# Kernel tuning notes

Hardware: AMD Instinct MI355X
Metric: run time of the kernel (lower is better)

## Reference

```python
"""Hybrid decoder layer (Griffin-style parallel gated merge of two token mixers, wrapped in a Conformer macaron FFN pair).

Per layer (pre-RMSNorm, plain residual adds):
  x = x + 1/2 * SwiGLU_1(RMSNorm(x))
  x = x + Mixer(RMSNorm(x))
  x = x + 1/2 * SwiGLU_2(RMSNorm(x))
then a final RMSNorm.
Mixer: one combined input projection whose columns are partitioned into
  [attn q | attn k | attn v | mLSTM q | mLSTM k | mLSTM v | mLSTM o | mLSTM i | mLSTM f | gate A | gate B]
  branch A: causal sliding-window (128) grouped-query attention with rotary and learned per-head sinks, banded 128-blocks
  branch B: chunkwise-parallel mLSTM matrix memory (exp input gate, sigmoid forget gate, max stabiliser), causal short conv on q/k, per-head norm, output gate
  each branch projected to D_MODEL, merged by per-channel sigmoid gates, then one output projection.
Input x: (BATCH, SEQ, D_MODEL) float32. Output: (BATCH, SEQ, D_MODEL).
"""
import jax, jax.numpy as jnp
from jax import lax
import numpy as np

D_MODEL = 1024
BATCH = 4
SEQ = 8192
DEPTH = 1

ATT_HEADS = 16
ATT_KV_HEADS = 4
ATT_HEAD_DIM = 64
ATT_WINDOW = 128
ATT_BLOCK = 128
ROPE_THETA = 10000.0
MLSTM_HEADS = 4
MLSTM_V_DIM = D_MODEL // MLSTM_HEADS
MLSTM_QK_DIM = MLSTM_V_DIM // 2
MLSTM_CHUNK = 128
MLSTM_CONV = 4
D_FF = 2816
RMS_EPS = 1e-5

ATT_Q_W = ATT_HEADS * ATT_HEAD_DIM
ATT_KV_W = ATT_KV_HEADS * ATT_HEAD_DIM
ML_QK_W = MLSTM_HEADS * MLSTM_QK_DIM
ML_V_W = MLSTM_HEADS * MLSTM_V_DIM
SPLITS = (ATT_Q_W, ATT_KV_W, ATT_KV_W, ML_QK_W, ML_QK_W, ML_V_W, ML_V_W,
          MLSTM_HEADS, MLSTM_HEADS, D_MODEL, D_MODEL)
IN_PROJ_W = sum(SPLITS)


def rms_norm(x, g):
    xf = x.astype(jnp.float32)
    y = xf * lax.rsqrt(jnp.mean(xf * xf, axis=-1, keepdims=True) + RMS_EPS)
    return (y * g.astype(jnp.float32)).astype(x.dtype)


def swiglu(h, w_gate, w_up, w_down):
    return (jax.nn.silu(h @ w_gate) * (h @ w_up)) @ w_down


def rope(x):
    half = x.shape[-1] // 2
    pos = jnp.arange(x.shape[1], dtype=jnp.float32)
    inv_freq = ROPE_THETA ** (-jnp.arange(half, dtype=jnp.float32) / half)
    ang = pos[:, None] * inv_freq[None, :]
    cos = jnp.cos(ang)[None, :, None, :]
    sin = jnp.sin(ang)[None, :, None, :]
    xf = x.astype(jnp.float32)
    x1, x2 = xf[..., :half], xf[..., half:]
    return jnp.concatenate([x1 * cos - x2 * sin, x2 * cos + x1 * sin], axis=-1).astype(x.dtype)


def sliding_window_attention(q, k, v, sinks):
    B, S = q.shape[0], q.shape[1]
    nb = S // ATT_BLOCK
    G = ATT_HEADS // ATT_KV_HEADS
    qb = q.reshape(B, nb, ATT_BLOCK, ATT_KV_HEADS, G, ATT_HEAD_DIM)

    def with_prev(t):
        tb = t.reshape(B, nb, ATT_BLOCK, ATT_KV_HEADS, ATT_HEAD_DIM)
        prev = jnp.pad(tb[:, :-1], ((0, 0), (1, 0), (0, 0), (0, 0), (0, 0)))
        return jnp.concatenate([prev, tb], axis=2)

    kb, vb = with_prev(k), with_prev(v)
    scores = jnp.einsum('bnqhgd,bnkhd->bnhgqk', qb, kb,
                        preferred_element_type=jnp.float32) * (ATT_HEAD_DIM ** -0.5)
    qi = jnp.arange(ATT_BLOCK)[:, None]
    kj = jnp.arange(2 * ATT_BLOCK)[None, :]
    rel = qi + ATT_BLOCK - kj
    band = (rel >= 0) & (rel < ATT_WINDOW)
    key_pos = jnp.arange(nb)[:, None, None] * ATT_BLOCK + kj[None] - ATT_BLOCK
    mask = band[None] & (key_pos >= 0)
    scores = jnp.where(mask[None, :, None, None], scores, -jnp.inf)
    sink = sinks.astype(jnp.float32).reshape(ATT_KV_HEADS, G)[None, None, :, :, None, None]
    m = jnp.maximum(scores.max(axis=-1, keepdims=True), sink)
    p = jnp.exp(scores - m)
    denom = p.sum(axis=-1, keepdims=True) + jnp.exp(sink - m)
    p = (p / denom).astype(v.dtype)
    out = jnp.einsum('bnhgqk,bnkhd->bnqhgd', p, vb)
    return out.reshape(B, S, ATT_Q_W)


def causal_depthwise_conv(x, w, b):
    K, C = w.shape
    y = lax.conv_general_dilated(x, w[:, None, :].astype(x.dtype), window_strides=(1,),
                                 padding=[(K - 1, 0)],
                                 dimension_numbers=('NWC', 'WIO', 'NWC'),
                                 feature_group_count=C)
    return y + b


def mlstm_chunkwise(q, k, v, i_pre, f_pre):
    B, S, H, Dk = q.shape
    Dv = v.shape[-1]
    L = MLSTM_CHUNK
    nc = S // L
    f32 = jnp.float32

    def chunks(t):
        return jnp.moveaxis(t.astype(f32).reshape(B, nc, L, H, -1), 3, 1)

    qc = chunks(q)
    kc = chunks(k) * (Dk ** -0.5)
    vc = chunks(v)
    ig = jnp.moveaxis(i_pre.astype(f32).reshape(B, nc, L, H), 3, 1)
    logf = jax.nn.log_sigmoid(jnp.moveaxis(f_pre.astype(f32).reshape(B, nc, L, H), 3, 1))
    b = jnp.cumsum(logf, axis=-1)
    b_end = b[..., -1]

    w_end = b_end[..., None] - b + ig
    m_loc = w_end.max(axis=-1)
    a = jnp.exp(w_end - m_loc[..., None])
    dC = jnp.einsum('bhclv,bhcld->bhcvd', a[..., None] * vc, kc)
    dn = jnp.einsum('bhcl,bhcld->bhcd', a, kc)

    def step(carry, inp):
        C, n, m = carry
        dC_c, dn_c, m_loc_c, b_end_c = inp
        m_new = jnp.maximum(b_end_c + m, m_loc_c)
        s_old = jnp.exp(b_end_c + m - m_new)
        s_new = jnp.exp(m_loc_c - m_new)
        C_new = s_old[..., None, None] * C + s_new[..., None, None] * dC_c
        n_new = s_old[..., None] * n + s_new[..., None] * dn_c
        return (C_new, n_new, m_new), (C, n, m)

    init = (jnp.zeros((B, H, Dv, Dk), f32), jnp.zeros((B, H, Dk), f32), jnp.zeros((B, H), f32))
    xs = (jnp.moveaxis(dC, 2, 0), jnp.moveaxis(dn, 2, 0),
          jnp.moveaxis(m_loc, 2, 0), jnp.moveaxis(b_end, 2, 0))
    _, (C_prev, n_prev, m_prev) = lax.scan(step, init, xs)
    C_prev = jnp.moveaxis(C_prev, 0, 2)
    n_prev = jnp.moveaxis(n_prev, 0, 2)
    m_prev = jnp.moveaxis(m_prev, 0, 2)

    causal = jnp.tril(jnp.ones((L, L), dtype=bool))
    log_d = jnp.where(causal, b[..., :, None] - b[..., None, :] + ig[..., None, :], -jnp.inf)
    log_inter = b + m_prev[..., None]
    m_t = jnp.maximum(log_d.max(axis=-1), log_inter)
    s = jnp.einsum('bhcld,bhcsd->bhcls', qc, kc) * jnp.exp(log_d - m_t[..., None])
    inter = jnp.exp(log_inter - m_t)
    num = (jnp.einsum('bhcls,bhcsv->bhclv', s, vc)
           + inter[..., None] * jnp.einsum('bhcld,bhcvd->bhclv', qc, C_prev))
    den = s.sum(axis=-1) + inter * jnp.einsum('bhcld,bhcd->bhcl', qc, n_prev)
    h = num / jnp.maximum(jnp.abs(den), jnp.exp(-m_t))[..., None]
    return jnp.moveaxis(h, 1, 3).reshape(B, S, H * Dv).astype(q.dtype)


def hybrid_mixer(h, w_in, b_i, b_f, attn_sinks, conv_w, conv_b, head_norm,
                 w_att, w_mlstm, w_out):
    B, S, _ = h.shape
    z = h @ w_in
    idx = np.cumsum(SPLITS)[:-1].tolist()
    q_a, k_a, v_a, q_m, k_m, v_m, o_m, i_m, f_m, g_a, g_m = jnp.split(z, idx, axis=-1)

    q_a = rope(q_a.reshape(B, S, ATT_HEADS, ATT_HEAD_DIM))
    k_a = rope(k_a.reshape(B, S, ATT_KV_HEADS, ATT_HEAD_DIM))
    v_a = v_a.reshape(B, S, ATT_KV_HEADS, ATT_HEAD_DIM)
    y_a = sliding_window_attention(q_a, k_a, v_a, attn_sinks) @ w_att

    qk = jax.nn.silu(causal_depthwise_conv(jnp.concatenate([q_m, k_m], axis=-1), conv_w, conv_b))
    q_m, k_m = qk[..., :ML_QK_W], qk[..., ML_QK_W:]
    h_m = mlstm_chunkwise(q_m.reshape(B, S, MLSTM_HEADS, MLSTM_QK_DIM),
                          k_m.reshape(B, S, MLSTM_HEADS, MLSTM_QK_DIM),
                          v_m.reshape(B, S, MLSTM_HEADS, MLSTM_V_DIM),
                          i_m + b_i, f_m + b_f)
    h_m = rms_norm(h_m.reshape(B, S, MLSTM_HEADS, MLSTM_V_DIM),
                   head_norm.reshape(MLSTM_HEADS, MLSTM_V_DIM)).reshape(B, S, ML_V_W)
    y_m = (jax.nn.sigmoid(o_m) * h_m) @ w_mlstm

    y = jax.nn.sigmoid(g_a) * y_a + jax.nn.sigmoid(g_m) * y_m
    return y @ w_out


def setup_inputs(seed: int = 0) -> dict:
    key = jax.random.key(seed)
    ks = jax.random.split(key, 24)
    f32 = jnp.float32

    def nrm(k, shape, scale):
        return jax.random.normal(k, shape, f32) * scale

    def gain(k, shape):
        return 1.0 + 0.02 * jax.random.normal(k, shape, f32)

    L = DEPTH
    return {
        "x": jax.random.normal(ks[0], (BATCH, SEQ, D_MODEL), f32),
        "ffn1_norm": gain(ks[1], (L, D_MODEL)),
        "ffn1_w_gate": nrm(ks[2], (L, D_MODEL, D_FF), D_MODEL ** -0.5),
        "ffn1_w_up": nrm(ks[3], (L, D_MODEL, D_FF), D_MODEL ** -0.5),
        "ffn1_w_down": nrm(ks[4], (L, D_FF, D_MODEL), D_FF ** -0.5),
        "mix_norm": gain(ks[5], (L, D_MODEL)),
        "w_in": nrm(ks[6], (L, D_MODEL, IN_PROJ_W), D_MODEL ** -0.5),
        "b_i": nrm(ks[7], (L, MLSTM_HEADS), 0.1),
        "b_f": jnp.linspace(3.0, 6.0, MLSTM_HEADS, dtype=f32)[None, :] + nrm(ks[8], (L, MLSTM_HEADS), 0.1),
        "attn_sinks": nrm(ks[9], (L, ATT_HEADS), 1.0),
        "conv_w": nrm(ks[10], (L, MLSTM_CONV, 2 * ML_QK_W), MLSTM_CONV ** -0.5),
        "conv_b": nrm(ks[11], (L, 2 * ML_QK_W), 0.01),
        "head_norm": gain(ks[12], (L, ML_V_W)),
        "w_att": nrm(ks[13], (L, ATT_Q_W, D_MODEL), ATT_Q_W ** -0.5),
        "w_mlstm": nrm(ks[14], (L, ML_V_W, D_MODEL), ML_V_W ** -0.5),
        "w_out": nrm(ks[15], (L, D_MODEL, D_MODEL), D_MODEL ** -0.5),
        "ffn2_norm": gain(ks[16], (L, D_MODEL)),
        "ffn2_w_gate": nrm(ks[17], (L, D_MODEL, D_FF), D_MODEL ** -0.5),
        "ffn2_w_up": nrm(ks[18], (L, D_MODEL, D_FF), D_MODEL ** -0.5),
        "ffn2_w_down": nrm(ks[19], (L, D_FF, D_MODEL), D_FF ** -0.5),
        "final_norm": gain(ks[20], (D_MODEL,)),
    }


def reference(x, ffn1_norm, ffn1_w_gate, ffn1_w_up, ffn1_w_down, mix_norm, w_in, b_i, b_f,
              attn_sinks, conv_w, conv_b, head_norm, w_att, w_mlstm, w_out,
              ffn2_norm, ffn2_w_gate, ffn2_w_up, ffn2_w_down, final_norm):
    for l in range(DEPTH):
        x = x + 0.5 * swiglu(rms_norm(x, ffn1_norm[l]), ffn1_w_gate[l], ffn1_w_up[l], ffn1_w_down[l])
        x = x + hybrid_mixer(rms_norm(x, mix_norm[l]), w_in[l], b_i[l], b_f[l], attn_sinks[l],
                             conv_w[l], conv_b[l], head_norm[l], w_att[l], w_mlstm[l], w_out[l])
        x = x + 0.5 * swiglu(rms_norm(x, ffn2_norm[l]), ffn2_w_gate[l], ffn2_w_up[l], ffn2_w_down[l])
    return rms_norm(x, final_norm)
```

## Files before the change

### kernel.hip

```cpp
#include <hip/hip_runtime.h>
#include <hip/hip_cooperative_groups.h>
#include <cstdio>
#include <cstdint>
#include <cmath>
namespace cg = cooperative_groups;

#ifndef MK_PER_PHASE_LAUNCH
#define MK_PER_PHASE_LAUNCH 0
#endif

namespace pg8 {
#define PG8_LAS __attribute__((address_space(3)))
typedef unsigned short bf16_t;
typedef short bf16x8 __attribute__((ext_vector_type(8)));
typedef float f32x4 __attribute__((ext_vector_type(4)));
typedef unsigned u32x4 __attribute__((ext_vector_type(4)));
constexpr int BM = 256, BK = 64, HALF = 128, HTB = HALF * BK * 2, STAGE_BYTES = 8 * HTB, NXCD = 8, WGM = 8;

__host__ __device__ __forceinline__ int lds_byte(int r, int c) { const int st = (r >> 4) * 2 + (c >> 5), rr = r & 15, cc = c & 31, ob = rr * 64 + cc * 2; return st * 1024 + (ob ^ (((ob >> 9) & 1) << 5)); }
__host__ __device__ __forceinline__ void stage_rc(int b, int& R, int& C) { const int st = b / 1024, sb = b % 1024, swz = sb ^ (((sb >> 9) & 1) << 5); R = (st >> 1) * 16 + swz / 64; C = (st & 1) * 32 + (swz % 64) / 2; }
__host__ __device__ __forceinline__ int perm32(int rho) { const int n = rho >> 4, i = rho & 15; return 8 * (i >> 2) + 4 * n + (i & 3); }

struct Unit { int pm, pn, kind; };
struct Gemm { const bf16_t* A0; const bf16_t* A1; const bf16_t* B0; const bf16_t* B1; int lda, K; };
// ... 55 lines not shown
struct EpiResid {
    const float* base; float* out; int ldc; float alpha;
    __device__ __forceinline__ bool operator()(f32x4 (&acc)[2][2][4][2], const Unit& u, int wr, int wc, int fr, int fq) const {
        const int row0 = u.pm * BM + wr * 64 + fr, col0 = u.pn * BM + wc * 32 + 8 * fq;
#pragma unroll
        for (int ai = 0; ai < 2; ++ai)
#pragma unroll
            for (int m = 0; m < 4; ++m) { const size_t off = (size_t)(row0 + ai * HALF + m * 16) * ldc + col0;
#pragma unroll
                for (int bj = 0; bj < 2; ++bj)
#pragma unroll
                    for (int n = 0; n < 2; ++n) { const f32x4 b = *(const f32x4*)(base + off + bj * HALF + 4 * n); *(f32x4*)(out + off + bj * HALF + 4 * n) = b + acc[ai][bj][m][n] * alpha; } }
        return true;
    }
};
struct EpiMix {
    const bf16_t* Z; bf16_t* Y; int ldz; int cga, cgm;
    __device__ __forceinline__ bool operator()(f32x4 (&acc)[2][2][4][2], const Unit& u, int wr, int wc, int fr, int fq) const {
        const int row0 = u.pm * BM + wr * 64 + fr, col0 = u.pn * BM + wc * 32 + 8 * fq;
#pragma unroll
        for (int ai = 0; ai < 2; ++ai)
#pragma unroll
            for (int m = 0; m < 4; ++m) { const size_t off = (size_t)(row0 + ai * HALF + m * 16) * ldz + col0;
#pragma unroll
                for (int bj = 0; bj < 2; ++bj) {
                    const u32x4 gm = *(const u32x4*)(Z + off + cgm + bj * HALF);
                    float dm[8] = {sigmoid_den(bf_lo(gm.x)), sigmoid_den(bf_hi(gm.x)), sigmoid_den(bf_lo(gm.y)), sigmoid_den(bf_hi(gm.y)), sigmoid_den(bf_lo(gm.z)), sigmoid_den(bf_hi(gm.z)), sigmoid_den(bf_lo(gm.w)), sigmoid_den(bf_hi(gm.w))};
                    if (u.kind == 0) {
                        const u32x4 ga = *(const u32x4*)(Z + off + cga + bj * HALF);
                        float da[8] = {sigmoid_den(bf_lo(ga.x)), sigmoid_den(bf_hi(ga.x)), sigmoid_den(bf_lo(ga.y)), sigmoid_den(bf_hi(ga.y)), sigmoid_den(bf_lo(ga.z)), sigmoid_den(bf_hi(ga.z)), sigmoid_den(bf_lo(ga.w)), sigmoid_den(bf_hi(ga.w))};
#pragma unroll
                        for (int n = 0; n < 2; ++n)
#pragma unroll
                            for (int e = 0; e < 4; ++e) acc[ai][bj][m][n][e] *= dm[4 * n + e] * __builtin_amdgcn_rcpf(da[4 * n + e]);
                    } else {
                        float r[8];
#pragma unroll
                        for (int n = 0; n < 2; ++n)
#pragma unroll
                            for (int e = 0; e < 4; ++e) r[4 * n + e] = acc[ai][bj][m][n][e] * __builtin_amdgcn_rcpf(dm[4 * n + e]);
                        u32x4 w; w.x = cvt_pk_bf16(r[0], r[1]); w.y = cvt_pk_bf16(r[2], r[3]); w.z = cvt_pk_bf16(r[4], r[5]); w.w = cvt_pk_bf16(r[6], r[7]);
                        *(u32x4*)(Y + off + bj * HALF) = w;
                    }
                } }
        return u.kind != 0;
    }
};

template <class Epi, class Sched>
__device__ __forceinline__ void gemm_phase(PG8_LAS unsigned char* lds, const Gemm g, const Sched& S, const Epi& E) {
    const int tid = threadIdx.x, wid = __builtin_amdgcn_readfirstlane(tid >> 6), lane = tid & 63, wr = wid >> 2, wc = wid & 3, fr = lane & 15, fq = lane >> 4;
    const int K = g.K, nt = K / BK, lda = g.lda;
    unsigned voffA[2], voffB[2];
#pragma unroll
    for (int i = 0; i < 2; ++i) { int R, C; stage_rc(tid * 16 + i * 8192, R, C); const int Rb = (R & ~31) + perm32(R & 31);
// ... 75 lines not shown
#undef PG8_LDB
#undef PG8_MMA
#undef PG8_WAIT_V
#undef PG8_WAIT_L
#undef PG8_BAR
#undef PG8_SCHED
}
}

typedef unsigned short bf16;
typedef float f32x4 __attribute__((ext_vector_type(4)));
typedef unsigned u32x4 __attribute__((ext_vector_type(4)));
typedef unsigned u32x2 __attribute__((ext_vector_type(2)));
#define LAS __attribute__((address_space(3)))

constexpr int BATCH = 4, SEQ = 8192, T = BATCH * SEQ, D = 1024, FF = 2816, NGU = 2 * FF, ZP = 6656, INW = 6664;
constexpr int ZQA = 0, ZKA = 1024, ZVA = 1280, ZQM = 1536, ZKM = 2048, ZVM = 2560, ZOM = 3584, ZGA = 4608, ZGM = 5632;
constexpr float RMS_EPS = 1e-5f;
constexpr size_t MiB = (size_t)1 << 20;
constexpr size_t WS_WA = 0, WS_WP = 17 * MiB, WS_ROPE = 23 * MiB, WS_GATE = 25 * MiB, WS_MISC = 26 * MiB, WS_HA = 28 * MiB, WS_Z = 92 * MiB, WS_END = 508 * MiB;
constexpr size_t WA_GU = 0, WA_DN = 11 * MiB;
constexpr int LDS_BYTES = 147456;
constexpr int NPHASE = 14;

struct Args {
    const float* in[21]; float* out; unsigned char* ws; float inv_freq[32]; int ph_lo, ph_hi;
};

__device__ __forceinline__ unsigned f2bf(float f) { unsigned u = __builtin_bit_cast(unsigned, f); return (u + 0x7fffu + ((u >> 16) & 1u)) >> 16; }
__device__ __forceinline__ unsigned pk2(float lo, float hi) { return f2bf(lo) | (f2bf(hi) << 16); }
__device__ __forceinline__ float bf2f(bf16 b) { return __uint_as_float((unsigned)b << 16); }
__device__ __forceinline__ float wave_sum(float v) {
#pragma unroll
    for (int o = 1; o < 64; o <<= 1) v += __shfl_xor(v, o);
    return v;
}

__device__ __forceinline__ void transpose_item(const float* W, int pitch, int src_col0, int K, bf16* WT, int dst_row0, int k0, LAS float* scr, int lane) {
    typedef float f32x2v __attribute__((ext_vector_type(2)));
#pragma unroll 8
    for (int i = 0; i < 32; ++i) { const int kk = 2 * i + (lane >> 5), cc = 2 * (lane & 31); const f32x2v v = *(const f32x2v*)(W + (size_t)(k0 + kk) * pitch + src_col0 + cc); scr[kk * 65 + cc] = v.x; scr[kk * 65 + cc + 1] = v.y; }
    asm volatile("s_waitcnt lgkmcnt(0)" ::: "memory");
    const int c = lane & 7;
#pragma unroll
    for (int j = 0; j < 8; ++j) { const int n = (lane >> 3) + 8 * j; const LAS float* s = scr + (8 * c) * 65 + n;
        u32x4 o; o.x = pk2(s[0 * 65], s[1 * 65]); o.y = pk2(s[2 * 65], s[3 * 65]); o.z = pk2(s[4 * 65], s[5 * 65]); o.w = pk2(s[6 * 65], s[7 * 65]);
        *(u32x4*)(WT + (size_t)(dst_row0 + n) * K + k0 + 8 * c) = o; }
    asm volatile("s_waitcnt lgkmcnt(0)" ::: "memory");
}
__device__ __forceinline__ void convert_weight(const float* W, int pitch, int K, int nblk, bf16* WT, int mode, int gw, int NGW, LAS float* scr, int lane) {
    const int nitems = (K / 64) * nblk;
    for (int it = gw; it < nitems; it += NGW) {
        const int kb = it / nblk, nb = it % nblk; int src = 64 * nb, dst = 64 * nb;
        if (mode == 1) dst = 256 * (src >> 7) + (src & 127);
        else if (mode == 2) dst = 256 * (src >> 7) + (src & 127) + 128;
        else if (mode == 3) src = dst < 4608 ? dst : dst + 8;
        transpose_item(W, pitch, src, K, WT, dst, 64 * kb, scr, lane);
    }
}

__device__ __forceinline__ void norm_row(const float* xrow, const float* gain, bf16* orow, int lane, f32x4 (&v)[4]) {
    const f32x4* xr = (const f32x4*)xrow + lane; const f32x4* gr = (const f32x4*)gain + lane;
    float s = 0.f;
#pragma unroll
    for (int j = 0; j < 4; ++j) { v[j] = xr[64 * j]; s += (v[j].x * v[j].x + v[j].y * v[j].y) + (v[j].z * v[j].z + v[j].w * v[j].w); }
    const float rstd = 1.0f / sqrtf(wave_sum(s) * (1.0f / D) + RMS_EPS);
    unsigned long long* o8 = (unsigned long long*)orow + lane;
#pragma unroll
    for (int j = 0; j < 4; ++j) { const f32x4 g = gr[64 * j]; v[j] = v[j] * rstd * g;
        o8[64 * j] = (unsigned long long)pk2(v[j].x, v[j].y) | ((unsigned long long)pk2(v[j].z, v[j].w) << 32); }
}
// ... 24 lines not shown
}
__device__ __forceinline__ void stage_conv(LAS unsigned char* img, const bf16* z, size_t tokb, int t0, int zcol0, const float* cw, const float* cbias, float scale, int tid) {
    const int cg8 = (tid & 15) * 8, lr = tid >> 4;
    float w[4][8], bb[8];
#pragma unroll
    for (int j = 0; j < 4; ++j) { const f32x4 a = *(const f32x4*)(cw + j * 1024 + cg8), b = *(const f32x4*)(cw + j * 1024 + cg8 + 4); w[j][0] = a.x; w[j][1] = a.y; w[j][2] = a.z; w[j][3] = a.w; w[j][4] = b.x; w[j][5] = b.y; w[j][6] = b.z; w[j][7] = b.w; }
    { const f32x4 a = *(const f32x4*)(cbias + cg8), b = *(const f32x4*)(cbias + cg8 + 4); bb[0] = a.x; bb[1] = a.y; bb[2] = a.z; bb[3] = a.w; bb[4] = b.x; bb[5] = b.y; bb[6] = b.z; bb[7] = b.w; }
    float r[7][8];
#pragma unroll
    for (int jj = 0; jj < 7; ++jj) { const int t = t0 + 4 * lr - 3 + jj; u32x4 v = {0u, 0u, 0u, 0u};
        if (t >= 0) v = *(const u32x4*)(z + (tokb + t) * ZP + zcol0 + cg8);
        r[jj][0] = pg8::bf_lo(v.x); r[jj][1] = pg8::bf_hi(v.x); r[jj][2] = pg8::bf_lo(v.y); r[jj][3] = pg8::bf_hi(v.y); r[jj][4] = pg8::bf_lo(v.z); r[jj][5] = pg8::bf_hi(v.z); r[jj][6] = pg8::bf_lo(v.w); r[jj][7] = pg8::bf_hi(v.w); }
#pragma unroll
    for (int i = 0; i < 4; ++i) { float y[8];
#pragma unroll
        for (int e = 0; e < 8; ++e) { float s = w[0][e] * r[i][e] + w[1][e] * r[i + 1][e] + w[2][e] * r[i + 2][e] + w[3][e] * r[i + 3][e] + bb[e]; y[e] = s / (1.0f + __expf(-s)) * scale; }
        u32x4 o; o.x = pk2(y[0], y[1]); o.y = pk2(y[2], y[3]); o.z = pk2(y[4], y[5]); o.w = pk2(y[6], y[7]);
        *(LAS u32x4*)(img + (4 * lr + i) * PQ + cg8 * 2) = o; }
}
template <bool SCALE> __device__ __forceinline__ void stage_v(LAS unsigned char* img, const bf16* z, size_t tok0, int h, const LAS float* aa, int tid) {
    const int v8 = (tid & 31) * 8, l0 = tid >> 5;
#pragma unroll
    for (int i = 0; i < 8; ++i) { const int l = l0 + 16 * i; u32x4 v = *(const u32x4*)(z + (tok0 + l) * ZP + ZVM + h * 256 + v8);
        if (SCALE) { const float a = aa[l]; v.x = pk2(pg8::bf_lo(v.x) * a, pg8::bf_hi(v.x) * a); v.y = pk2(pg8::bf_lo(v.y) * a, pg8::bf_hi(v.y) * a); v.z = pk2(pg8::bf_lo(v.z) * a, pg8::bf_hi(v.z) * a); v.w = pk2(pg8::bf_lo(v.w) * a, pg8::bf_hi(v.w) * a); }
        *(LAS u32x4*)(img + l * PV + v8 * 2) = v; }
}
__device__ __forceinline__ void scan_add2(float a0, float a1, int lane, float& s0, float& s1) {
    float p = a0 + a1;
#pragma unroll
    for (int o = 1; o < 64; o <<= 1) { const float t = __shfl_up(p, o); if (lane >= o) p += t; }
    s1 = p; s0 = p - a1;
// ... 22 lines not shown
    }
    stage_conv(kimg, z, tokb, c * 128, ZKM + h * 128, conv_w + 512 + h * 128, conv_b + 512 + h * 128, 0.08838834764831845f, tid);
    __syncthreads();
    stage_v<true>(vimg, z, tok0, h, aa, tid);
    __syncthreads();
    { const int d = tid >> 2, part = tid & 3; float s = 0.f;
#pragma unroll 4
      for (int l = part * 32; l < part * 32 + 32; ++l) s += aa[l] * bf2f(*(const LAS bf16*)(kimg + l * PQ + d * 2));
      s += __shfl_xor(s, 1); s += __shfl_xor(s, 2);
      if (part == 0) dn[(size_t)item * 128 + d] = s; }
    f32x16 acc[4];
#pragma unroll
    for (int dt = 0; dt < 4; ++dt)
#pragma unroll
        for (int i = 0; i < 16; ++i) acc[dt][i] = 0.f;
#pragma unroll 2
    for (int ks = 0; ks < 8; ++ks) { const bf16x8 bv = trread<false>(vimg, PV, 16 * ks, 32 * wave, lane);
#pragma unroll
        for (int dt = 0; dt < 4; ++dt) { const bf16x8 ak = trread<false>(kimg, PQ, 16 * ks, 32 * dt, lane); acc[dt] = MFMA32(ak, bv, acc[dt]); } }
    const int r = lane & 31, hh = lane >> 5;
    bf16* orow = dC + (size_t)item * 32768 + (size_t)(32 * wave + r) * 128;
#pragma unroll
    for (int dt = 0; dt < 4; ++dt)
#pragma unroll
        for (int g = 0; g < 4; ++g) { u32x2 o; o.x = pk2(acc[dt][4 * g], acc[dt][4 * g + 1]); o.y = pk2(acc[dt][4 * g + 2], acc[dt][4 * g + 3]); *(u32x2*)(orow + 32 * dt + 8 * g + 4 * hh) = o; }
}
__device__ __forceinline__ void scan_phase(bf16* dC, float* dn, const float* mloc, const float* bend, float* mprev, int G, int tid) {
    for (int gidx = blockIdx.x * 512 + tid; gidx < 16 * 8192; gidx += G * 512) {
        const int bh = gidx >> 13, e4 = gidx & 8191;
        bf16* base = dC + (size_t)bh * 64 * 32768 + (size_t)e4 * 4;
        float C0 = 0.f, C1 = 0.f, C2 = 0.f, C3 = 0.f, m = 0.f;
        u32x2 ld[8];
#pragma unroll
        for (int k = 0; k < 8; ++k) ld[k] = *(const u32x2*)(base + (size_t)k * 32768);
// ... 11 lines not shown
            for (int k = 0; k < 8; ++k) ld[k] = nx[k];
        }
        if (gidx < 16 * 128) {
            const int bh2 = gidx >> 7, d = gidx & 127; float n = 0.f, m2 = 0.f;
            for (int c = 0; c < 64; ++c) { float* p = dn + (size_t)(bh2 * 64 + c) * 128 + d; const float dv = (c < 63) ? *p : 0.f; *p = n;
                if (c < 63) { const float ml = mloc[bh2 * 64 + c], be = bend[bh2 * 64 + c]; const float mn = fmaxf(be + m2, ml); n = __expf(be + m2 - mn) * n + __expf(ml - mn) * dv; m2 = mn; } }
        }
    }
}
constexpr int OFF_Q3 = 0, OFF_K3 = 34816, OFF_V3 = 69632, OFF_F3 = 69632 + 67584;
__device__ __forceinline__ void out_item(bf16* z, const float* gates, const float* conv_w, const float* conv_b, const bf16* Cprev, const float* nprev, const float* mprev, const float* hn, int item, LAS unsigned char* L, int tid, int lane, int wave) {
    const int b = item >> 8, h = (item >> 6) & 3, c = item & 63;
    const size_t tokb = (size_t)b * SEQ, tok0 = tokb + (size_t)c * 128;
    LAS unsigned char* qimg = L + OFF_Q3; LAS unsigned char* kimg = L + OFF_K3; LAS unsigned char* vimg = L + OFF_V3;
    LAS float* lf = (LAS float*)(L + OFF_F3); LAS float* ig = lf + 128; LAS float* bc = lf + 256; LAS float* uu = lf + 384; LAS float* gm = lf + 512; LAS float* np = lf + 640; LAS float* part = lf + 768;
    __syncthreads();
    if (wave == 0) {
        const float lf0 = gates[(tok0 + 2 * lane) * 8 + 4 + h], lf1 = gates[(tok0 + 2 * lane + 1) * 8 + 4 + h], ig0 = gates[(tok0 + 2 * lane) * 8 + h], ig1 = gates[(tok0 + 2 * lane + 1) * 8 + h];
        float b0, b1; scan_add2(lf0, lf1, lane, b0, b1);
        const float u0 = ig0 - b0, u1 = ig1 - b1; float g0, g1; scan_max2(u0, u1, lane, g0, g1);
        bc[2 * lane] = b0; bc[2 * lane + 1] = b1; uu[2 * lane] = u0; uu[2 * lane + 1] = u1; gm[2 * lane] = g0; gm[2 * lane + 1] = g1;
    } else if (wave == 1 || wave == 2) np[tid - 64] = nprev[(size_t)item * 128 + tid - 64];
    stage_conv(qimg, z, tokb, c * 128, ZQM + h * 128, conv_w + h * 128, conv_b + h * 128, 1.0f, tid);
    stage_conv(kimg, z, tokb, c * 128, ZKM + h * 128, conv_w + 512 + h * 128, conv_b + 512 + h * 128, 0.08838834764831845f, tid);
    stage_v<false>(vimg, z, tok0, h, nullptr, tid);
    __syncthreads();
    const float mp = mprev[item];
    const int lw = wave & 3, vw = wave >> 2, r = lane & 31, hh = lane >> 5, l = 32 * lw + r;
    const float b_l = bc[l], mt = fmaxf(b_l + gm[l], b_l + mp), inter = __expf(b_l + mp - mt), e0 = b_l - mt;
    f32x16 S[4];
#pragma unroll
    for (int st = 0; st < 4; ++st)
#pragma unroll
        for (int i = 0; i < 16; ++i) S[st][i] = 0.f;
#pragma unroll
    for (int ks = 0; ks < 8; ++ks) { const bf16x8 bq = rowread(qimg, PQ, 32 * lw, 16 * ks, lane);
#pragma unroll
        for (int st = 0; st < 4; ++st) if (st <= lw) { const bf16x8 ak = rowread(kimg, PQ, 32 * st, 16 * ks, lane); S[st] = MFMA32(ak, bq, S[st]); } }
    float dsum = 0.f;
#pragma unroll
    for (int st = 0; st < 4; ++st) if (st <= lw) {
#pragma unroll
        for (int g = 0; g < 4; ++g) { const int s0 = 32 * st + 8 * g + 4 * hh; const f32x4 u4 = *(const LAS f32x4*)(uu + s0);
#pragma unroll
            for (int e = 0; e < 4; ++e) { const float w = (s0 + e <= l) ? __expf(e0 + u4[e]) : 0.f; const float v = S[st][4 * g + e] * w; S[st][4 * g + e] = v; dsum += v; } } }
    dsum += __shfl_xor(dsum, 32);
    bf16x8 fr[4][2];
#pragma unroll
    for (int st = 0; st < 4; ++st) { fr[st][0] = pack8(S[st], 0); fr[st][1] = pack8(S[st], 1); }
    float qn = 0.f;
#pragma unroll
    for (int d8 = 0; d8 < 8; ++d8) { const bf16x8 qf = *(const LAS bf16x8*)(qimg + l * PQ + (64 * hh + 8 * d8) * 2); const f32x4 na = *(const LAS f32x4*)(np + 64 * hh + 8 * d8), nb = *(const LAS f32x4*)(np + 64 * hh + 8 * d8 + 4);
        qn += bf2f((bf16)qf[0]) * na.x + bf2f((bf16)qf[1]) * na.y + bf2f((bf16)qf[2]) * na.z + bf2f((bf16)qf[3]) * na.w + bf2f((bf16)qf[4]) * nb.x + bf2f((bf16)qf[5]) * nb.y + bf2f((bf16)qf[6]) * nb.z + bf2f((bf16)qf[7]) * nb.w; }
    qn += __shfl_xor(qn, 32);
    const float den = dsum + inter * qn, rden = 1.0f / fmaxf(fabsf(den), __expf(-mt));
    f32x16 O[4];
#pragma unroll
    for (int vt = 0; vt < 4; ++vt)
#pragma unroll
        for (int i = 0; i < 16; ++i) O[vt][i] = 0.f;
    const bf16* cp = Cprev + (size_t)item * 32768 + (size_t)(128 * vw + r) * 128 + 8 * hh;
#pragma unroll
    for (int ks = 0; ks < 8; ++ks) { const bf16x8 bq = rowread(qimg, PQ, 32 * lw, 16 * ks, lane);
#pragma unroll
        for (int vt = 0; vt < 4; ++vt) { const bf16x8 ac = *(const bf16x8*)(cp + vt * 4096 + 16 * ks); O[vt] = MFMA32(ac, bq, O[vt]); } }
#pragma unroll
    for (int vt = 0; vt < 4; ++vt)
#pragma unroll
        for (int i = 0; i < 16; ++i) O[vt][i] *= inter;
#pragma unroll
    for (int st = 0; st < 4; ++st) if (st <= lw) {
#pragma unroll
        for (int s2 = 0; s2 < 2; ++s2)
#pragma unroll
            for (int vt = 0; vt < 4; ++vt) { const bf16x8 av = trread<true>(vimg, PV, 32 * st + 16 * s2, 128 * vw + 32 * vt, lane); O[vt] = MFMA32(av, fr[st][s2], O[vt]); } }
    float ss = 0.f;
#pragma unroll
    for (int vt = 0; vt < 4; ++vt)
#pragma unroll
        for (int i = 0; i < 16; ++i) { const float v = O[vt][i] * rden; O[vt][i] = v; ss += v * v; }
    ss += __shfl_xor(ss, 32);
    if (hh == 0) part[vw * 128 + l] = ss;
    __syncthreads();
    const float rstd = 1.0f / sqrtf((part[l] + part[128 + l]) * (1.0f / 256.0f) + RMS_EPS);
    bf16* orow = z + (tok0 + l) * ZP + ZOM + h * 256;
#pragma unroll
    for (int vt = 0; vt < 4; ++vt)
#pragma unroll
        for (int g = 0; g < 4; ++g) { const int v0 = 128 * vw + 32 * vt + 8 * g + 4 * hh; const u32x2 ow = *(const u32x2*)(orow + v0); const f32x4 gn = *(const f32x4*)(hn + h * 256 + v0);
            const float r0 = O[vt][4 * g] * rstd * gn.x / (1.0f + __expf(-pg8::bf_lo(ow.x))), r1 = O[vt][4 * g + 1] * rstd * gn.y / (1.0f + __expf(-pg8::bf_hi(ow.x)));
            const float r2 = O[vt][4 * g + 2] * rstd * gn.z / (1.0f + __expf(-pg8::bf_lo(ow.y))), r3 = O[vt][4 * g + 3] * rstd * gn.w / (1.0f + __expf(-pg8::bf_hi(ow.y)));
            u32x2 o; o.x = pk2(r0, r1); o.y = pk2(r2, r3); *(u32x2*)(orow + v0) = o; }
}
}


namespace at {
using namespace mm;
constexpr int PK = 144;
constexpr int OFF_K = 0, OFF_V = 256 * PK;
__device__ __forceinline__ void unpack8(const u32x4 v, float (&x)[8]) { x[0] = pg8::bf_lo(v.x); x[1] = pg8::bf_hi(v.x); x[2] = pg8::bf_lo(v.y); x[3] = pg8::bf_hi(v.y); x[4] = pg8::bf_lo(v.z); x[5] = pg8::bf_hi(v.z); x[6] = pg8::bf_lo(v.w); x[7] = pg8::bf_hi(v.w); }
__device__ __forceinline__ void load8f(const float* p, float (&x)[8]) { const f32x4 a = *(const f32x4*)p, b = *(const f32x4*)(p + 4); x[0] = a.x; x[1] = a.y; x[2] = a.z; x[3] = a.w; x[4] = b.x; x[5] = b.y; x[6] = b.z; x[7] = b.w; }
__device__ __forceinline__ bf16x8 cvt8(const float (&y)[8]) { f32x8 v;
#pragma unroll
    for (int e = 0; e < 8; ++e) v[e] = y[e];
    return __builtin_bit_cast(bf16x8, __builtin_convertvector(v, bfv8)); }
// ... 193 lines not shown
    }
    SEAM(0);
    if (IN(1)) {
        pg8::Gemm g{hA, hA, Wgu, Wgu, D, D}; pg8::StaticOrder S; S.init(T, NGU, G, (int)blockIdx.x);
        pg8::EpiSwiGLU E{HID, FF};
        pg8::gemm_phase<pg8::EpiSwiGLU, pg8::StaticOrder>((PG8_LAS unsigned char*)lds, g, S, E);
    }
    SEAM(1);
    if (IN(2)) {
        pg8::Gemm g{HID, HID, Wdn, Wdn, FF, FF}; pg8::StaticOrder S; S.init(T, D, G, (int)blockIdx.x);
        pg8::EpiResid E{x, out, D, 0.5f};
        pg8::gemm_phase<pg8::EpiResid, pg8::StaticOrder>((PG8_LAS unsigned char*)lds, g, S, E);
    }
    SEAM(2);
    if (IN(3)) {
        convert_weight(args.in[6], INW, D, ZP / 64, WA, 3, gw, NGW, scr, lane);
        const float* win = args.in[6];
        f32x4 wga[16], wgb[16];
#pragma unroll
        for (int j = 0; j < 4; ++j)
#pragma unroll
            for (int e = 0; e < 4; ++e) { const int k = 256 * j + 4 * lane + e; wga[4 * j + e] = *(const f32x4*)(win + (size_t)k * INW + 4608); wgb[4 * j + e] = *(const f32x4*)(win + (size_t)k * INW + 4612); }
        for (int r = gw; r < T; r += NGW) {
            f32x4 v[4]; norm_row(out + (size_t)r * D, args.in[5], hA + (size_t)r * D, lane, v);
            float gsum[8];
#pragma unroll
            for (int e = 0; e < 8; ++e) gsum[e] = 0.f;
#pragma unroll
            for (int j = 0; j < 4; ++j)
#pragma unroll
                for (int e = 0; e < 4; ++e) { const f32x4 wa = wga[4 * j + e], wb = wgb[4 * j + e]; const float hv = v[j][e];
                    gsum[0] += hv * wa.x; gsum[1] += hv * wa.y; gsum[2] += hv * wa.z; gsum[3] += hv * wa.w; gsum[4] += hv * wb.x; gsum[5] += hv * wb.y; gsum[6] += hv * wb.z; gsum[7] += hv * wb.w; }
#pragma unroll
            for (int e = 0; e < 8; ++e) gsum[e] = wave_sum(gsum[e]);
            if (lane < 8) {
                float val = lane == 0 ? gsum[0] : lane == 1 ? gsum[1] : lane == 2 ? gsum[2] : lane == 3 ? gsum[3] : lane == 4 ? gsum[4] : lane == 5 ? gsum[5] : lane == 6 ? gsum[6] : gsum[7];
                if (lane < 4) val += args.in[7][lane];
                else { const float xx = val + args.in[8][lane - 4]; val = fminf(xx, 0.f) - log1pf(expf(-fabsf(xx))); }
                gates[(size_t)r * 8 + lane] = val;
            }
        }
    }
    SEAM(3);
    if (IN(4)) {
        pg8::Gemm g{hA, hA, WA, WA, D, D}; pg8::StaticOrder S; S.init(T, ZP, G, (int)blockIdx.x);
        pg8::EpiBf16 E{Z, ZP};
        pg8::gemm_phase<pg8::EpiBf16, pg8::StaticOrder>((PG8_LAS unsigned char*)lds, g, S, E);
    }
    SEAM(4);
    if (IN(5)) {
        for (int it = blockIdx.x; it < 1024; it += G) if ((it & 63) != 63) mm::dc_item(Z, gates, args.in[10], args.in[11], hA, dnb, mlocb, bendb, it, (LAS unsigned char*)lds, tid, lane, wave);
        for (int it = blockIdx.x; it < 1024; it += G) at::attn_item(Z, rope_cos, rope_sin, args.in[9], it, (LAS unsigned char*)lds, tid, lane, wave);
    }
    SEAM(5);
    if (IN(6)) {
        __syncthreads();
        mm::scan_phase(hA, dnb, mlocb, bendb, mprevb, G, tid);
        convert_weight(args.in[17], FF, D, FF / 64, Wgu, 1, gw, NGW, scr, lane);
        convert_weight(args.in[18], FF, D, FF / 64, Wgu, 2, gw, NGW, scr, lane);
        convert_weight(args.in[19], D, FF, D / 64, Wdn, 0, gw, NGW, scr, lane);
    }
    SEAM(6);
    if (IN(7)) {
        for (int it = blockIdx.x; it < 1024; it += G) mm::out_item(Z, gates, args.in[10], args.in[11], hA, dnb, mprevb, args.in[12], it, (LAS unsigned char*)lds, tid, lane, wave);
    }
    SEAM(7);
    if (IN(8)) {
        pg8::Gemm g{Z + ZQA, Z + ZOM, Watt, Wml, ZP, D}; pg8::PairOrder S; S.so.init(T, D, G, (int)blockIdx.x);
        pg8::EpiMix E{Z, Z + ZQM, ZP, ZGA, ZGM};
        pg8::gemm_phase<pg8::EpiMix, pg8::PairOrder>((PG8_LAS unsigned char*)lds, g, S, E);
    }
    SEAM(8);
    if (IN(9)) {
        pg8::Gemm g{Z + ZQM, Z + ZQM, Wout, Wout, ZP, D}; pg8::StaticOrder S; S.init(T, D, G, (int)blockIdx.x);
        pg8::EpiResid E{out, out, D, 1.0f};
        pg8::gemm_phase<pg8::EpiResid, pg8::StaticOrder>((PG8_LAS unsigned char*)lds, g, S, E);
    }
    SEAM(9);
    if (IN(10)) {
        for (int r = gw; r < T; r += NGW) { f32x4 v[4]; norm_row(out + (size_t)r * D, args.in[16], hA + (size_t)r * D, lane, v); }
    }
    SEAM(10);
    if (IN(11)) {
        pg8::Gemm g{hA, hA, Wgu, Wgu, D, D}; pg8::StaticOrder S; S.init(T, NGU, G, (int)blockIdx.x);
// ... 52 lines not shown
```

Before: 2.270 ms.

## Precompute gate sigmoid ratios in in-proj epilogue and software-pipeline mLSTM MFMA loops

The input-projection GEMM now interleaves gate-A and gate-B columns so a single tile holds both gates. Its epilogue computes the sigmoid ratio and the reciprocal directly and stores them as bf16 in a thread-ordered buffer, which shrinks the Z row pitch and lets the merge epilogue do a plain multiply. The mLSTM chunk and output kernels get register double-buffered LDS reads with sched barriers. Cprev loads are hoisted before the barrier, and the causal st<=lw skip is dropped. The change also swaps divisions for rcp and uses a hardware bf16 pack, which adds extra MFMA work on masked tiles and a small rounding difference.

```diff
diff --git a/kernel.hip b/kernel.hip
--- a/kernel.hip
+++ b/kernel.hip
@@ -93,31 +93,60 @@
         return true;
     }
 };
+struct EpiZG {
+    bf16_t* O; int ldc; u32x4* GR; u32x4* GS;
+    __device__ __forceinline__ bool operator()(f32x4 (&acc)[2][2][4][2], const Unit& u, int wr, int wc, int fr, int fq) const {
+        if (u.pn < 18) {
+            const int row0 = u.pm * BM + wr * 64 + fr, col0 = u.pn * BM + wc * 32 + 8 * fq;
+#pragma unroll
+            for (int ai = 0; ai < 2; ++ai)
+#pragma unroll
+                for (int m = 0; m < 4; ++m) { bf16_t* rowp = O + (size_t)(row0 + ai * HALF + m * 16) * ldc + col0;
+#pragma unroll
+                    for (int bj = 0; bj < 2; ++bj) { const f32x4 v0 = acc[ai][bj][m][0], v1 = acc[ai][bj][m][1];
+                        u32x4 w; w.x = cvt_pk_bf16(v0[0], v0[1]); w.y = cvt_pk_bf16(v0[2], v0[3]); w.z = cvt_pk_bf16(v1[0], v1[1]); w.w = cvt_pk_bf16(v1[2], v1[3]);
+                        *(u32x4*)(rowp + bj * HALF) = w; } }
+        } else {
+            const int t = u.pn - 18; const size_t base = (size_t)(u.pm * 8 + t) * 8 * 512 + threadIdx.x;
+#pragma unroll
+            for (int ai = 0; ai < 2; ++ai)
+#pragma unroll
+                for (int m = 0; m < 4; ++m) { float rho[8], sm[8];
+#pragma unroll
+                    for (int n = 0; n < 2; ++n)
+#pragma unroll
+                        for (int e = 0; e < 4; ++e) { const float da = sigmoid_den(acc[ai][0][m][n][e]), dm = sigmoid_den(acc[ai][1][m][n][e]); const float s = __builtin_amdgcn_rcpf(dm); sm[4 * n + e] = s; rho[4 * n + e] = dm * __builtin_amdgcn_rcpf(da); }
+                    u32x4 wr_, ws_; wr_.x = cvt_pk_bf16(rho[0], rho[1]); wr_.y = cvt_pk_bf16(rho[2], rho[3]); wr_.z = cvt_pk_bf16(rho[4], rho[5]); wr_.w = cvt_pk_bf16(rho[6], rho[7]);
+                    ws_.x = cvt_pk_bf16(sm[0], sm[1]); ws_.y = cvt_pk_bf16(sm[2], sm[3]); ws_.z = cvt_pk_bf16(sm[4], sm[5]); ws_.w = cvt_pk_bf16(sm[6], sm[7]);
+                    GR[base + (size_t)(ai * 4 + m) * 512] = wr_; GS[base + (size_t)(ai * 4 + m) * 512] = ws_; }
+        }
+        return true;
+    }
+};
 struct EpiMix {
-    const bf16_t* Z; bf16_t* Y; int ldz; int cga, cgm;
+    bf16_t* Y; int ldy; const u32x4* GR; const u32x4* GS;
     __device__ __forceinline__ bool operator()(f32x4 (&acc)[2][2][4][2], const Unit& u, int wr, int wc, int fr, int fq) const {
         const int row0 = u.pm * BM + wr * 64 + fr, col0 = u.pn * BM + wc * 32 + 8 * fq;
+        const u32x4* G = u.kind == 0 ? GR : GS;
 #pragma unroll
         for (int ai = 0; ai < 2; ++ai)
 #pragma unroll
-            for (int m = 0; m < 4; ++m) { const size_t off = (size_t)(row0 + ai * HALF + m * 16) * ldz + col0;
+            for (int m = 0; m < 4; ++m) { const size_t off = (size_t)(row0 + ai * HALF + m * 16) * ldy + col0;
 #pragma unroll
                 for (int bj = 0; bj < 2; ++bj) {
-                    const u32x4 gm = *(const u32x4*)(Z + off + cgm + bj * HALF);
-                    float dm[8] = {sigmoid_den(bf_lo(gm.x)), sigmoid_den(bf_hi(gm.x)), sigmoid_den(bf_lo(gm.y)), sigmoid_den(bf_hi(gm.y)), sigmoid_den(bf_lo(gm.z)), sigmoid_den(bf_hi(gm.z)), sigmoid_den(bf_lo(gm.w)), sigmoid_den(bf_hi(gm.w))};
+                    const u32x4 gv = G[(size_t)((u.pm * 8 + 2 * u.pn + bj) * 8 + ai * 4 + m) * 512 + threadIdx.x];
+                    const float f[8] = {bf_lo(gv.x), bf_hi(gv.x), bf_lo(gv.y), bf_hi(gv.y), bf_lo(gv.z), bf_hi(gv.z), bf_lo(gv.w), bf_hi(gv.w)};
                     if (u.kind == 0) {
-                        const u32x4 ga = *(const u32x4*)(Z + off + cga + bj * HALF);
-                        float da[8] = {sigmoid_den(bf_lo(ga.x)), sigmoid_den(bf_hi(ga.x)), sigmoid_den(bf_lo(ga.y)), sigmoid_den(bf_hi(ga.y)), sigmoid_den(bf_lo(ga.z)), sigmoid_den(bf_hi(ga.z)), sigmoid_den(bf_lo(ga.w)), sigmoid_den(bf_hi(ga.w))};
 #pragma unroll
                         for (int n = 0; n < 2; ++n)
 #pragma unroll
-                            for (int e = 0; e < 4; ++e) acc[ai][bj][m][n][e] *= dm[4 * n + e] * __builtin_amdgcn_rcpf(da[4 * n + e]);
+                            for (int e = 0; e < 4; ++e) acc[ai][bj][m][n][e] *= f[4 * n + e];
                     } else {
                         float r[8];
 #pragma unroll
                         for (int n = 0; n < 2; ++n)
 #pragma unroll
-                            for (int e = 0; e < 4; ++e) r[4 * n + e] = acc[ai][bj][m][n][e] * __builtin_amdgcn_rcpf(dm[4 * n + e]);
+                            for (int e = 0; e < 4; ++e) r[4 * n + e] = acc[ai][bj][m][n][e] * f[4 * n + e];
                         u32x4 w; w.x = cvt_pk_bf16(r[0], r[1]); w.y = cvt_pk_bf16(r[2], r[3]); w.z = cvt_pk_bf16(r[4], r[5]); w.w = cvt_pk_bf16(r[6], r[7]);
                         *(u32x4*)(Y + off + bj * HALF) = w;
                     }
@@ -223,11 +252,11 @@
 typedef unsigned u32x2 __attribute__((ext_vector_type(2)));
 #define LAS __attribute__((address_space(3)))
 
-constexpr int BATCH = 4, SEQ = 8192, T = BATCH * SEQ, D = 1024, FF = 2816, NGU = 2 * FF, ZP = 6656, INW = 6664;
+constexpr int BATCH = 4, SEQ = 8192, T = BATCH * SEQ, D = 1024, FF = 2816, NGU = 2 * FF, ZP = 4608, ZN = 6656, INW = 6664;
 constexpr int ZQA = 0, ZKA = 1024, ZVA = 1280, ZQM = 1536, ZKM = 2048, ZVM = 2560, ZOM = 3584, ZGA = 4608, ZGM = 5632;
 constexpr float RMS_EPS = 1e-5f;
 constexpr size_t MiB = (size_t)1 << 20;
-constexpr size_t WS_WA = 0, WS_WP = 17 * MiB, WS_ROPE = 23 * MiB, WS_GATE = 25 * MiB, WS_MISC = 26 * MiB, WS_HA = 28 * MiB, WS_Z = 92 * MiB, WS_END = 508 * MiB;
+constexpr size_t WS_WA = 0, WS_WP = 17 * MiB, WS_ROPE = 23 * MiB, WS_GATE = 25 * MiB, WS_MISC = 26 * MiB, WS_HA = 28 * MiB, WS_Z = 92 * MiB, WS_GR = 380 * MiB, WS_GS = 444 * MiB, WS_END = 508 * MiB;
 constexpr size_t WA_GU = 0, WA_DN = 11 * MiB;
 constexpr int LDS_BYTES = 147456;
 constexpr int NPHASE = 14;
@@ -237,7 +266,9 @@
 };
 
 __device__ __forceinline__ unsigned f2bf(float f) { unsigned u = __builtin_bit_cast(unsigned, f); return (u + 0x7fffu + ((u >> 16) & 1u)) >> 16; }
-__device__ __forceinline__ unsigned pk2(float lo, float hi) { return f2bf(lo) | (f2bf(hi) << 16); }
+typedef float f32x2_t __attribute__((ext_vector_type(2)));
+typedef __bf16 bf16x2_t __attribute__((ext_vector_type(2)));
+__device__ __forceinline__ unsigned pk2(float lo, float hi) { return __builtin_bit_cast(unsigned, __builtin_convertvector((f32x2_t){lo, hi}, bf16x2_t)); }
 __device__ __forceinline__ float bf2f(bf16 b) { return __uint_as_float((unsigned)b << 16); }
 __device__ __forceinline__ float wave_sum(float v) {
 #pragma unroll
@@ -263,7 +294,7 @@
         const int kb = it / nblk, nb = it % nblk; int src = 64 * nb, dst = 64 * nb;
         if (mode == 1) dst = 256 * (src >> 7) + (src & 127);
         else if (mode == 2) dst = 256 * (src >> 7) + (src & 127) + 128;
-        else if (mode == 3) src = dst < 4608 ? dst : dst + 8;
+        else if (mode == 3) { if (dst >= 4608) { const int rel = dst - 4608, t = rel >> 8, w = rel & 255; src = 4616 + ((w & 128) ? 1024 : 0) + 128 * t + (w & 127); } }
         transpose_item(W, pitch, src, K, WT, dst, 64 * kb, scr, lane);
     }
 }
@@ -318,7 +349,7 @@
 #pragma unroll
     for (int i = 0; i < 4; ++i) { float y[8];
 #pragma unroll
-        for (int e = 0; e < 8; ++e) { float s = w[0][e] * r[i][e] + w[1][e] * r[i + 1][e] + w[2][e] * r[i + 2][e] + w[3][e] * r[i + 3][e] + bb[e]; y[e] = s / (1.0f + __expf(-s)) * scale; }
+        for (int e = 0; e < 8; ++e) { float s = w[0][e] * r[i][e] + w[1][e] * r[i + 1][e] + w[2][e] * r[i + 2][e] + w[3][e] * r[i + 3][e] + bb[e]; y[e] = s * __builtin_amdgcn_rcpf(1.0f + __expf(-s)) * scale; }
         u32x4 o; o.x = pk2(y[0], y[1]); o.y = pk2(y[2], y[3]); o.z = pk2(y[4], y[5]); o.w = pk2(y[6], y[7]);
         *(LAS u32x4*)(img + (4 * lr + i) * PQ + cg8 * 2) = o; }
 }
@@ -371,10 +402,25 @@
     for (int dt = 0; dt < 4; ++dt)
 #pragma unroll
         for (int i = 0; i < 16; ++i) acc[dt][i] = 0.f;
-#pragma unroll 2
-    for (int ks = 0; ks < 8; ++ks) { const bf16x8 bv = trread<false>(vimg, PV, 16 * ks, 32 * wave, lane);
-#pragma unroll
-        for (int dt = 0; dt < 4; ++dt) { const bf16x8 ak = trread<false>(kimg, PQ, 16 * ks, 32 * dt, lane); acc[dt] = MFMA32(ak, bv, acc[dt]); } }
+    {
+        bf16x8 bvc = trread<false>(vimg, PV, 0, 32 * wave, lane), akc[4];
+#pragma unroll
+        for (int dt = 0; dt < 4; ++dt) akc[dt] = trread<false>(kimg, PQ, 0, 32 * dt, lane);
+#pragma unroll
+        for (int ks = 0; ks < 8; ++ks) {
+            bf16x8 bvn = bvc, akn[4] = {akc[0], akc[1], akc[2], akc[3]};
+            if (ks < 7) { bvn = trread<false>(vimg, PV, 16 * (ks + 1), 32 * wave, lane);
+#pragma unroll
+                for (int dt = 0; dt < 4; ++dt) akn[dt] = trread<false>(kimg, PQ, 16 * (ks + 1), 32 * dt, lane); }
+            __builtin_amdgcn_sched_barrier(0);
+#pragma unroll
+            for (int dt = 0; dt < 4; ++dt) acc[dt] = MFMA32(akc[dt], bvc, acc[dt]);
+            __builtin_amdgcn_sched_barrier(0);
+            bvc = bvn;
+#pragma unroll
+            for (int dt = 0; dt < 4; ++dt) akc[dt] = akn[dt];
+        }
+    }
     const int r = lane & 31, hh = lane >> 5;
     bf16* orow = dC + (size_t)item * 32768 + (size_t)(32 * wave + r) * 128;
 #pragma unroll
@@ -416,6 +462,13 @@
     const size_t tokb = (size_t)b * SEQ, tok0 = tokb + (size_t)c * 128;
     LAS unsigned char* qimg = L + OFF_Q3; LAS unsigned char* kimg = L + OFF_K3; LAS unsigned char* vimg = L + OFF_V3;
     LAS float* lf = (LAS float*)(L + OFF_F3); LAS float* ig = lf + 128; LAS float* bc = lf + 256; LAS float* uu = lf + 384; LAS float* gm = lf + 512; LAS float* np = lf + 640; LAS float* part = lf + 768;
+    const int lw = wave & 3, vw = wave >> 2, r = lane & 31, hh = lane >> 5, l = 32 * lw + r;
+    const bf16* cp = Cprev + (size_t)item * 32768 + (size_t)(128 * vw + r) * 128 + 8 * hh;
+    bf16x8 cpa[2][4];
+#pragma unroll
+    for (int ks = 0; ks < 2; ++ks)
+#pragma unroll
+        for (int vt = 0; vt < 4; ++vt) cpa[ks][vt] = *(const bf16x8*)(cp + vt * 4096 + 16 * ks);
     __syncthreads();
     if (wave == 0) {
         const float lf0 = gates[(tok0 + 2 * lane) * 8 + 4 + h], lf1 = gates[(tok0 + 2 * lane + 1) * 8 + 4 + h], ig0 = gates[(tok0 + 2 * lane) * 8 + h], ig1 = gates[(tok0 + 2 * lane + 1) * 8 + h];
@@ -428,20 +481,60 @@
     stage_v<false>(vimg, z, tok0, h, nullptr, tid);
     __syncthreads();
     const float mp = mprev[item];
-    const int lw = wave & 3, vw = wave >> 2, r = lane & 31, hh = lane >> 5, l = 32 * lw + r;
     const float b_l = bc[l], mt = fmaxf(b_l + gm[l], b_l + mp), inter = __expf(b_l + mp - mt), e0 = b_l - mt;
+    bf16x8 cpb[6][4];
+#pragma unroll
+    for (int ks = 0; ks < 6; ++ks)
+#pragma unroll
+        for (int vt = 0; vt < 4; ++vt) cpb[ks][vt] = *(const bf16x8*)(cp + vt * 4096 + 16 * (ks + 2));
+    f32x16 O[4];
+#pragma unroll
+    for (int vt = 0; vt < 4; ++vt)
+#pragma unroll
+        for (int i = 0; i < 16; ++i) O[vt][i] = 0.f;
+    {
+        bf16x8 bqc = rowread(qimg, PQ, 32 * lw, 0, lane);
+#pragma unroll
+        for (int ks = 0; ks < 8; ++ks) {
+            bf16x8 bqn = bqc; if (ks < 7) bqn = rowread(qimg, PQ, 32 * lw, 16 * (ks + 1), lane);
+            __builtin_amdgcn_sched_barrier(0);
+#pragma unroll
+            for (int vt = 0; vt < 4; ++vt) O[vt] = MFMA32(ks < 2 ? cpa[ks][vt] : cpb[ks - 2][vt], bqc, O[vt]);
+            __builtin_amdgcn_sched_barrier(0);
+            bqc = bqn;
+        }
+    }
+#pragma unroll
+    for (int vt = 0; vt < 4; ++vt)
+#pragma unroll
+        for (int i = 0; i < 16; ++i) O[vt][i] *= inter;
     f32x16 S[4];
 #pragma unroll
     for (int st = 0; st < 4; ++st)
 #pragma unroll
         for (int i = 0; i < 16; ++i) S[st][i] = 0.f;
-#pragma unroll
-    for (int ks = 0; ks < 8; ++ks) { const bf16x8 bq = rowread(qimg, PQ, 32 * lw, 16 * ks, lane);
-#pragma unroll
-        for (int st = 0; st < 4; ++st) if (st <= lw) { const bf16x8 ak = rowread(kimg, PQ, 32 * st, 16 * ks, lane); S[st] = MFMA32(ak, bq, S[st]); } }
+    {
+        bf16x8 bqc = rowread(qimg, PQ, 32 * lw, 0, lane), akc[4];
+#pragma unroll
+        for (int st = 0; st < 4; ++st) akc[st] = rowread(kimg, PQ, 32 * st, 0, lane);
+#pragma unroll
+        for (int ks = 0; ks < 8; ++ks) {
+            bf16x8 bqn = bqc, akn[4] = {akc[0], akc[1], akc[2], akc[3]};
+            if (ks < 7) { bqn = rowread(qimg, PQ, 32 * lw, 16 * (ks + 1), lane);
+#pragma unroll
+                for (int st = 0; st < 4; ++st) akn[st] = rowread(kimg, PQ, 32 * st, 16 * (ks + 1), lane); }
+            __builtin_amdgcn_sched_barrier(0);
+#pragma unroll
+            for (int st = 0; st < 4; ++st) S[st] = MFMA32(akc[st], bqc, S[st]);
+            __builtin_amdgcn_sched_barrier(0);
+            bqc = bqn;
+#pragma unroll
+            for (int st = 0; st < 4; ++st) akc[st] = akn[st];
+        }
+    }
     float dsum = 0.f;
 #pragma unroll
-    for (int st = 0; st < 4; ++st) if (st <= lw) {
+    for (int st = 0; st < 4; ++st) {
 #pragma unroll
         for (int g = 0; g < 4; ++g) { const int s0 = 32 * st + 8 * g + 4 * hh; const f32x4 u4 = *(const LAS f32x4*)(uu + s0);
 #pragma unroll
@@ -456,26 +549,25 @@
         qn += bf2f((bf16)qf[0]) * na.x + bf2f((bf16)qf[1]) * na.y + bf2f((bf16)qf[2]) * na.z + bf2f((bf16)qf[3]) * na.w + bf2f((bf16)qf[4]) * nb.x + bf2f((bf16)qf[5]) * nb.y + bf2f((bf16)qf[6]) * nb.z + bf2f((bf16)qf[7]) * nb.w; }
     qn += __shfl_xor(qn, 32);
     const float den = dsum + inter * qn, rden = 1.0f / fmaxf(fabsf(den), __expf(-mt));
-    f32x16 O[4];
-#pragma unroll
-    for (int vt = 0; vt < 4; ++vt)
-#pragma unroll
-        for (int i = 0; i < 16; ++i) O[vt][i] = 0.f;
-    const bf16* cp = Cprev + (size_t)item * 32768 + (size_t)(128 * vw + r) * 128 + 8 * hh;
-#pragma unroll
-    for (int ks = 0; ks < 8; ++ks) { const bf16x8 bq = rowread(qimg, PQ, 32 * lw, 16 * ks, lane);
-#pragma unroll
-        for (int vt = 0; vt < 4; ++vt) { const bf16x8 ac = *(const bf16x8*)(cp + vt * 4096 + 16 * ks); O[vt] = MFMA32(ac, bq, O[vt]); } }
-#pragma unroll
-    for (int vt = 0; vt < 4; ++vt)
-#pragma unroll
-        for (int i = 0; i < 16; ++i) O[vt][i] *= inter;
-#pragma unroll
-    for (int st = 0; st < 4; ++st) if (st <= lw) {
-#pragma unroll
-        for (int s2 = 0; s2 < 2; ++s2)
-#pragma unroll
-            for (int vt = 0; vt < 4; ++vt) { const bf16x8 av = trread<true>(vimg, PV, 32 * st + 16 * s2, 128 * vw + 32 * vt, lane); O[vt] = MFMA32(av, fr[st][s2], O[vt]); } }
+    {
+        bf16x8 avc[4];
+#pragma unroll
+        for (int vt = 0; vt < 4; ++vt) avc[vt] = trread<true>(vimg, PV, 0, 128 * vw + 32 * vt, lane);
+#pragma unroll
+        for (int step = 0; step < 8; ++step) {
+            bf16x8 avn[4] = {avc[0], avc[1], avc[2], avc[3]};
+            if (step < 7) {
+#pragma unroll
+                for (int vt = 0; vt < 4; ++vt) avn[vt] = trread<true>(vimg, PV, 16 * (step + 1), 128 * vw + 32 * vt, lane); }
+            __builtin_amdgcn_sched_barrier(0);
+#pragma unroll
+            for (int vt = 0; vt < 4; ++vt) O[vt] = MFMA32(avc[vt], fr[step >> 1][step & 1], O[vt]);
+            __builtin_amdgcn_sched_barrier(0);
+#pragma unroll
+            for (int vt = 0; vt < 4; ++vt) avc[vt] = avn[vt];
+        }
+    }
+    bf16* orow = z + (tok0 + l) * ZP + ZOM + h * 256;
     float ss = 0.f;
 #pragma unroll
     for (int vt = 0; vt < 4; ++vt)
@@ -485,13 +577,12 @@
     if (hh == 0) part[vw * 128 + l] = ss;
     __syncthreads();
     const float rstd = 1.0f / sqrtf((part[l] + part[128 + l]) * (1.0f / 256.0f) + RMS_EPS);
-    bf16* orow = z + (tok0 + l) * ZP + ZOM + h * 256;
 #pragma unroll
     for (int vt = 0; vt < 4; ++vt)
 #pragma unroll
         for (int g = 0; g < 4; ++g) { const int v0 = 128 * vw + 32 * vt + 8 * g + 4 * hh; const u32x2 ow = *(const u32x2*)(orow + v0); const f32x4 gn = *(const f32x4*)(hn + h * 256 + v0);
-            const float r0 = O[vt][4 * g] * rstd * gn.x / (1.0f + __expf(-pg8::bf_lo(ow.x))), r1 = O[vt][4 * g + 1] * rstd * gn.y / (1.0f + __expf(-pg8::bf_hi(ow.x)));
-            const float r2 = O[vt][4 * g + 2] * rstd * gn.z / (1.0f + __expf(-pg8::bf_lo(ow.y))), r3 = O[vt][4 * g + 3] * rstd * gn.w / (1.0f + __expf(-pg8::bf_hi(ow.y)));
+            const float r0 = O[vt][4 * g] * rstd * gn.x * __builtin_amdgcn_rcpf(1.0f + __expf(-pg8::bf_lo(ow.x))), r1 = O[vt][4 * g + 1] * rstd * gn.y * __builtin_amdgcn_rcpf(1.0f + __expf(-pg8::bf_hi(ow.x)));
+            const float r2 = O[vt][4 * g + 2] * rstd * gn.z * __builtin_amdgcn_rcpf(1.0f + __expf(-pg8::bf_lo(ow.y))), r3 = O[vt][4 * g + 3] * rstd * gn.w * __builtin_amdgcn_rcpf(1.0f + __expf(-pg8::bf_hi(ow.y)));
             u32x2 o; o.x = pk2(r0, r1); o.y = pk2(r2, r3); *(u32x2*)(orow + v0) = o; }
 }
 }
@@ -715,7 +806,7 @@
     }
     SEAM(2);
     if (IN(3)) {
-        convert_weight(args.in[6], INW, D, ZP / 64, WA, 3, gw, NGW, scr, lane);
+        convert_weight(args.in[6], INW, D, ZN / 64, WA, 3, gw, NGW, scr, lane);
         const float* win = args.in[6];
         f32x4 wga[16], wgb[16];
 #pragma unroll
@@ -744,9 +835,9 @@
     }
     SEAM(3);
     if (IN(4)) {
-        pg8::Gemm g{hA, hA, WA, WA, D, D}; pg8::StaticOrder S; S.init(T, ZP, G, (int)blockIdx.x);
-        pg8::EpiBf16 E{Z, ZP};
-        pg8::gemm_phase<pg8::EpiBf16, pg8::StaticOrder>((PG8_LAS unsigned char*)lds, g, S, E);
+        pg8::Gemm g{hA, hA, WA, WA, D, D}; pg8::StaticOrder S; S.init(T, ZN, G, (int)blockIdx.x);
+        pg8::EpiZG E{Z, ZP, (pg8::u32x4*)(ws + WS_GR), (pg8::u32x4*)(ws + WS_GS)};
+        pg8::gemm_phase<pg8::EpiZG, pg8::StaticOrder>((PG8_LAS unsigned char*)lds, g, S, E);
     }
     SEAM(4);
     if (IN(5)) {
@@ -768,7 +859,7 @@
     SEAM(7);
     if (IN(8)) {
         pg8::Gemm g{Z + ZQA, Z + ZOM, Watt, Wml, ZP, D}; pg8::PairOrder S; S.so.init(T, D, G, (int)blockIdx.x);
-        pg8::EpiMix E{Z, Z + ZQM, ZP, ZGA, ZGM};
+        pg8::EpiMix E{Z + ZQM, ZP, (const pg8::u32x4*)(ws + WS_GR), (const pg8::u32x4*)(ws + WS_GS)};
         pg8::gemm_phase<pg8::EpiMix, pg8::PairOrder>((PG8_LAS unsigned char*)lds, g, S, E);
     }
     SEAM(8);
```

After: 2.210 ms. -2.6%, faster.
